# Kernel optimization log

Hardware: AMD Instinct MI355X
Metric: run time of the kernel (lower is better)

The kernel has to match this reference:

```python
import jax, jax.numpy as jnp
from jax import lax

D_MODEL = 2048
BATCH = 2
SEQ = 8192
DEPTH = 4
DEC_BATCH = 16
DEC_SEQ = 64

CHUNK = 64
N_MIXERS = 2
N_RWKV_LAYERS = (DEPTH + 1) // 2
N_GLA_LAYERS = DEPTH // 2
RWKV_HEAD = 64
RWKV_HEADS = D_MODEL // RWKV_HEAD
RWKV_DECAY_LORA = 96
RWKV_AAA_LORA = 96
RWKV_MV_LORA = 64
RWKV_GATE_LORA = 256
RWKV_GN_EPS = 64e-5
GLA_HEADS = 4
GLA_DK = D_MODEL // 2
GLA_DV = D_MODEL
GLA_HEAD_K = GLA_DK // GLA_HEADS
GLA_HEAD_V = GLA_DV // GLA_HEADS
GLA_GATE_RANK = 16
GLA_GATE_NORMALIZER = 16.0
GLA_NORM_EPS = 1e-5
FFN_HIDDEN = 5632
CONV_WIDTH = 3
NORM_EPS = 1e-6


def rmsnorm(x, g):
    xf = x.astype(jnp.float32)
    y = xf * lax.rsqrt(jnp.mean(xf * xf, axis=-1, keepdims=True) + NORM_EPS)
    return y.astype(x.dtype) * g


def _wkv7_step(S, inp):
    r, d, k, v, kk, a = inp
    sa = jnp.einsum('bhvk,bhk->bhv', S, -kk)
    S = S * d[:, :, None, :] + sa[..., None] * (kk * a)[:, :, None, :] + v[..., None] * k[:, :, None, :]
    o = jnp.einsum('bhvk,bhk->bhv', S, r)
    return S, o


def rwkv7_time_mix(x, x_prev, wkv0, v_first, vres, mix, w0, w1, w2, a0, a1, a2,
                   g1, g2, k_k, k_a, r_k, wr, wk, wv, wo, lnx_w, lnx_b):
    B, T, D = x.shape
    H, N = RWKV_HEADS, RWKV_HEAD
    xx = jnp.concatenate([x_prev[:, None, :].astype(x.dtype), x[:, :-1, :]], axis=1) - x
    xr, xw, xk, xv, xa, xg = [x + xx * mix[m] for m in range(6)]
    r = xr @ wr
    w = -jax.nn.softplus(-(w0 + jnp.tanh(xw @ w1) @ w2)) - 0.5
    k = xk @ wk
    v = xv @ wv
    if vres is None:
        v_first = v
    else:
        v0, v1, v2 = vres
        v = v + (v_first - v) * jax.nn.sigmoid(v0 + (xv @ v1) @ v2)
    a = jax.nn.sigmoid(a0 + (xa @ a1) @ a2)
    g = jax.nn.sigmoid(xg @ g1) @ g2
    kk = (k * k_k).reshape(B, T, H, N).astype(jnp.float32)
    kk = kk / jnp.maximum(jnp.sqrt(jnp.sum(kk * kk, axis=-1, keepdims=True)), 1e-12)
    k = k * (1 + (a - 1) * k_a)
    heads = lambda t: t.reshape(B, T, H, N).astype(jnp.float32)
    rh, kh, vh, ah = heads(r), heads(k), heads(v), heads(a)
    dh = jnp.exp(-jnp.exp(heads(w)))
    tmaj = lambda t: jnp.moveaxis(t, 1, 0)
    S, o = lax.scan(_wkv7_step, wkv0.astype(jnp.float32),
                    (tmaj(rh), tmaj(dh), tmaj(kh), tmaj(vh), tmaj(kk), tmaj(ah)))
    o = jnp.moveaxis(o, 0, 1)
    mu = jnp.mean(o, axis=-1, keepdims=True)
    var = jnp.mean(jnp.square(o - mu), axis=-1, keepdims=True)
    o = ((o - mu) * lax.rsqrt(var + RWKV_GN_EPS)).reshape(B, T, D).astype(x.dtype) * lnx_w + lnx_b
    bonus = (jnp.sum(rh * kh * r_k, axis=-1, keepdims=True) * vh).reshape(B, T, D).astype(x.dtype)
    out = ((o + bonus) * g) @ wo
    return out, x[:, -1, :], S.astype(wkv0.dtype), v_first


def gla_chunked(q, k, v, g, S0):
    B, H, T, DK = q.shape
    C = min(CHUNK, T)
    n = T // C
    blk = lambda t: jnp.moveaxis(t.reshape(B, H, n, C, t.shape[-1]), 2, 0)
    causal = jnp.tril(jnp.ones((C, C), dtype=bool))

    def step(S, inp):
        qc, kc, vc, gc = inp
        cum = jnp.cumsum(gc, axis=-2)
        last = cum[:, :, -1:, :]
        qe = qc * jnp.exp(cum)
        ke = kc * jnp.exp(-cum)
        scores = jnp.where(causal, jnp.einsum('bhid,bhjd->bhij', qe, ke), 0.0)
        o = jnp.einsum('bhij,bhjv->bhiv', scores, vc) + jnp.einsum('bhid,bhdv->bhiv', qe, S)
        S = S * jnp.exp(last)[:, :, 0, :, None] + jnp.einsum('bhjd,bhjv->bhdv', kc * jnp.exp(last - cum), vc)
        return S, o

    S, o = lax.scan(step, S0, (blk(q), blk(k), blk(v), blk(g)))
    o = jnp.moveaxis(o, 0, 2).reshape(B, H, T, v.shape[-1])
    return o, S


def gla_time_mix(x, S0, w_in, gk_w2, gk_b, head_norm, wo):
    B, T, D = x.shape
    proj = x @ w_in
    q, k, v, gate, lr = jnp.split(
        proj, [GLA_DK, 2 * GLA_DK, 2 * GLA_DK + GLA_DV, 2 * GLA_DK + 2 * GLA_DV], axis=-1)
    gk = jax.nn.log_sigmoid((lr @ gk_w2 + gk_b).astype(jnp.float32)) / GLA_GATE_NORMALIZER
    hk = lambda t: t.reshape(B, T, GLA_HEADS, GLA_HEAD_K).transpose(0, 2, 1, 3).astype(jnp.float32)
    qh = hk(q) * GLA_HEAD_K ** -0.5
    kh, gh = hk(k), hk(gk)
    vh = v.reshape(B, T, GLA_HEADS, GLA_HEAD_V).transpose(0, 2, 1, 3).astype(jnp.float32)
    o, S = gla_chunked(qh, kh, vh, gh, S0.astype(jnp.float32))
    o = o * lax.rsqrt(jnp.mean(o * o, axis=-1, keepdims=True) + GLA_NORM_EPS)
    o = o.transpose(0, 2, 1, 3).astype(x.dtype) * head_norm
    o = o.reshape(B, T, GLA_DV) * jax.nn.silu(gate)
    return o @ wo, S.astype(S0.dtype)


def conv_ffn(x, conv_state, w_up, conv_w, conv_b, w_down):
    T = x.shape[1]
    u = x @ w_up
    up = jnp.concatenate([conv_state.astype(u.dtype), u], axis=1)
    c = conv_b + sum(conv_w[i] * up[:, i:i + T] for i in range(CONV_WIDTH))
    val, gate = jnp.split(c, 2, axis=-1)
    return (jax.nn.silu(gate) * val) @ w_down, up[:, T:]


def run_trunk(x, shift_st, wkv_st, gla_st, conv_st, prm):
    new_shift, new_wkv, new_gla, new_conv = [], [], [], []
    v_first = None
    for i in range(DEPTH):
        h = rmsnorm(x, prm['norm_mix'][i])
        j = i // N_MIXERS
        if i % N_MIXERS == 0:
            vres = None if j == 0 else (prm['rwkv_v0'][j - 1], prm['rwkv_v1'][j - 1], prm['rwkv_v2'][j - 1])
            out, s_shift, s_wkv, v_first = rwkv7_time_mix(
                h, shift_st[j], wkv_st[j], v_first, vres, prm['rwkv_mix'][j],
                prm['rwkv_w0'][j], prm['rwkv_w1'][j], prm['rwkv_w2'][j],
                prm['rwkv_a0'][j], prm['rwkv_a1'][j], prm['rwkv_a2'][j],
                prm['rwkv_g1'][j], prm['rwkv_g2'][j], prm['rwkv_k_k'][j], prm['rwkv_k_a'][j],
                prm['rwkv_r_k'][j], prm['rwkv_wr'][j], prm['rwkv_wk'][j], prm['rwkv_wv'][j],
                prm['rwkv_wo'][j], prm['rwkv_lnx_w'][j], prm['rwkv_lnx_b'][j])
            new_shift.append(s_shift)
            new_wkv.append(s_wkv)
        else:
            out, s_gla = gla_time_mix(h, gla_st[j], prm['gla_w_in'][j], prm['gla_gk_w2'][j],
                                      prm['gla_gk_b'][j], prm['gla_head_norm'][j], prm['gla_wo'][j])
            new_gla.append(s_gla)
        x = x + out
        h = rmsnorm(x, prm['norm_ffn'][i])
        out, s_conv = conv_ffn(h, conv_st[i], prm['ffn_w_up'][i], prm['ffn_conv_w'][i],
                               prm['ffn_conv_b'][i], prm['ffn_w_down'][i])
        new_conv.append(s_conv)
        x = x + out
    y = rmsnorm(x, prm['norm_final'])
    return y, jnp.stack(new_shift), jnp.stack(new_wkv), jnp.stack(new_gla), jnp.stack(new_conv)


def setup_inputs(seed: int = 0) -> dict:
    key = jax.random.key(seed)
    ks = jax.random.split(key, 40)
    f32 = jnp.float32
    nrm = lambda k, shape, s: jax.random.normal(k, shape, f32) * s
    LA, LB, D, H, N, F2 = N_RWKV_LAYERS, N_GLA_LAYERS, D_MODEL, RWKV_HEADS, RWKV_HEAD, 2 * FFN_HIDDEN
    w_in_cols = 2 * GLA_DK + 2 * GLA_DV + GLA_GATE_RANK
    conv_shift = jnp.zeros((CONV_WIDTH, F2), f32).at[CONV_WIDTH - 1].set(1.0)
    return {
        'x_prompt': nrm(ks[0], (BATCH, SEQ, D), 1.0),
        'x_sample': nrm(ks[1], (DEC_BATCH, DEC_SEQ, D), 1.0),
        'state_rwkv_shift': nrm(ks[2], (LA, DEC_BATCH, D), 1.0),
        'state_rwkv_wkv': nrm(ks[3], (LA, DEC_BATCH, H, N, N), 0.2),
        'state_gla': nrm(ks[4], (LB, DEC_BATCH, GLA_HEADS, GLA_HEAD_K, GLA_HEAD_V), 0.1),
        'state_ffn_conv': nrm(ks[5], (DEPTH, DEC_BATCH, CONV_WIDTH - 1, F2), 1.0),
        'norm_mix': 1.0 + nrm(ks[6], (DEPTH, D), 0.02),
        'norm_ffn': 1.0 + nrm(ks[7], (DEPTH, D), 0.02),
        'norm_final': 1.0 + nrm(ks[8], (D,), 0.02),
        'rwkv_mix': jax.random.uniform(ks[9], (LA, 6, D), f32),
        'rwkv_w0': jax.random.uniform(ks[10], (LA, D), f32, -6.0, -1.0),
        'rwkv_w1': nrm(ks[11], (LA, D, RWKV_DECAY_LORA), D ** -0.5),
        'rwkv_w2': nrm(ks[12], (LA, RWKV_DECAY_LORA, D), 0.1 * RWKV_DECAY_LORA ** -0.5),
        'rwkv_a0': nrm(ks[13], (LA, D), 0.1),
        'rwkv_a1': nrm(ks[14], (LA, D, RWKV_AAA_LORA), D ** -0.5),
        'rwkv_a2': nrm(ks[15], (LA, RWKV_AAA_LORA, D), 0.1 * RWKV_AAA_LORA ** -0.5),
        'rwkv_v0': nrm(ks[16], (LA - 1, D), 0.1),
        'rwkv_v1': nrm(ks[17], (LA - 1, D, RWKV_MV_LORA), D ** -0.5),
        'rwkv_v2': nrm(ks[18], (LA - 1, RWKV_MV_LORA, D), 0.1 * RWKV_MV_LORA ** -0.5),
        'rwkv_g1': nrm(ks[19], (LA, D, RWKV_GATE_LORA), D ** -0.5),
        'rwkv_g2': nrm(ks[20], (LA, RWKV_GATE_LORA, D), RWKV_GATE_LORA ** -0.5),
        'rwkv_k_k': 0.85 + nrm(ks[21], (LA, D), 0.05),
        'rwkv_k_a': 1.0 + nrm(ks[22], (LA, D), 0.05),
        'rwkv_r_k': nrm(ks[23], (LA, H, N), 0.1),
        'rwkv_wr': nrm(ks[24], (LA, D, D), D ** -0.5),
        'rwkv_wk': nrm(ks[25], (LA, D, D), D ** -0.5),
        'rwkv_wv': nrm(ks[26], (LA, D, D), D ** -0.5),
        'rwkv_wo': nrm(ks[27], (LA, D, D), 0.5 * D ** -0.5),
        'rwkv_lnx_w': 1.0 + nrm(ks[28], (LA, D), 0.02),
        'rwkv_lnx_b': nrm(ks[29], (LA, D), 0.01),
        'gla_w_in': nrm(ks[30], (LB, D, w_in_cols), D ** -0.5),
        'gla_gk_w2': nrm(ks[31], (LB, GLA_GATE_RANK, GLA_DK), GLA_GATE_RANK ** -0.5),
        'gla_gk_b': nrm(ks[32], (LB, GLA_DK), 0.1),
        'gla_head_norm': 1.0 + nrm(ks[33], (LB, GLA_HEAD_V), 0.02),
        'gla_wo': nrm(ks[34], (LB, GLA_DV, D), 0.5 * GLA_DV ** -0.5),
        'ffn_w_up': nrm(ks[35], (DEPTH, D, F2), D ** -0.5),
        'ffn_conv_w': conv_shift + nrm(ks[36], (DEPTH, CONV_WIDTH, F2), 0.3),
        'ffn_conv_b': nrm(ks[37], (DEPTH, F2), 0.01),
        'ffn_w_down': nrm(ks[38], (DEPTH, FFN_HIDDEN, D), 0.5 * FFN_HIDDEN ** -0.5),
    }
# ... rest of the reference not shown
```

## Files before the change

kernel.hip:

```cpp
#include <hip/hip_runtime.h>
#include <hip/hip_cooperative_groups.h>
#include <cstdio>
#include <cstdint>
namespace cg = cooperative_groups;

#define LAS __attribute__((address_space(3)))
typedef unsigned short bf16_t;
typedef short bf16x8 __attribute__((ext_vector_type(8)));
typedef float f32x4 __attribute__((ext_vector_type(4)));
typedef float f32x16 __attribute__((ext_vector_type(16)));
typedef unsigned u32x4 __attribute__((ext_vector_type(4)));
typedef unsigned u32x2 __attribute__((ext_vector_type(2)));

constexpr int DM = 2048, MROWS = 17408, MPROMPT = 16384;
constexpr int FH = 5632, F2 = 11264;
constexpr int LDS_BYTES = 147456;
constexpr size_t MiB = 1u << 20;
constexpr size_t WS_WT = 1 * MiB;
constexpr size_t WS_A = 411 * MiB;
constexpr size_t WS_B = 819 * MiB;
constexpr size_t WS_VF = 1227 * MiB;
constexpr size_t WS_END = 1295 * MiB;
constexpr size_t ACT = (size_t)MROWS * DM;
constexpr size_t RW_SZ = (size_t)7168 * 2048 + (size_t)8192 * 256 + (size_t)2048 * 2048;
// ... 197 lines not shown
    __device__ __forceinline__ void operator()(int row, int col, f32x4 a, f32x4 b, int) const {
        store8bf(U + (size_t)row * F2 + col, a, b);
        if (row < MPROMPT) { const int t = row & 8191; if (t >= 8190) { float* p = pconv + ((size_t)((row >> 13) * 2 + (t - 8190))) * F2 + col; *(f32x4*)p = a; *(f32x4*)(p + 4) = b; } }
        else { const int rr = row - MPROMPT, t = rr & 63; if (t >= 62) { float* p = sconv + ((size_t)((rr >> 6) * 2 + (t - 62))) * F2 + col; *(f32x4*)p = a; *(f32x4*)(p + 4) = b; } } } };

__device__ __forceinline__ void tr_item(const float* W, int K, int N, bf16_t* WT, int Kpad, int Npad, float* scr, int item, int lane) {
    const int nblk = Npad / 64, kb = item / nblk, nb = item % nblk, k0 = 64 * kb, n0 = 64 * nb;
    const int n4 = n0 + (lane & 15) * 4;
    f32x4 v[16];
#pragma unroll
    for (int i = 0; i < 16; ++i) { const int k = k0 + 4 * i + (lane >> 4); v[i] = (k < K && n4 < N) ? *(const f32x4*)(W + (size_t)k * N + n4) : (f32x4){0.f, 0.f, 0.f, 0.f}; }
#pragma unroll
    for (int i = 0; i < 16; ++i) { float* d = scr + (4 * i + (lane >> 4)) * 65 + (lane & 15) * 4; d[0] = v[i][0]; d[1] = v[i][1]; d[2] = v[i][2]; d[3] = v[i][3]; }
    asm volatile("s_waitcnt lgkmcnt(0)" ::: "memory");
    const int c = lane & 7;
#pragma unroll
    for (int j = 0; j < 8; ++j) { const int nn = (lane >> 3) + 8 * j; const float* s = scr + (8 * c) * 65 + nn;
        u32x4 o; o.x = cvt_pk_bf16(s[0 * 65], s[1 * 65]); o.y = cvt_pk_bf16(s[2 * 65], s[3 * 65]); o.z = cvt_pk_bf16(s[4 * 65], s[5 * 65]); o.w = cvt_pk_bf16(s[6 * 65], s[7 * 65]);
        *(u32x4*)(WT + (size_t)(n0 + nn) * Kpad + k0 + 8 * c) = o; }
    asm volatile("s_waitcnt lgkmcnt(0)" ::: "memory");
}

struct P { const float* in[39]; float* out; unsigned char* ws; };

__device__ __forceinline__ void row_info(int row, int& t, int& len, int& b, bool& prompt) {
    if (row < MPROMPT) { prompt = true; b = row >> 13; t = row & 8191; len = 8192; }
    else { prompt = false; const int rr = row - MPROMPT; b = rr >> 6; t = rr & 63; len = 64; }
}

__device__ __forceinline__ const float* ldp(const unsigned long long* tab, int i) {
    const unsigned long long v = tab[i];
    const unsigned lo = __builtin_amdgcn_readfirstlane((unsigned)v), hi = __builtin_amdgcn_readfirstlane((unsigned)(v >> 32));
    const __attribute__((address_space(1))) float* g = (const __attribute__((address_space(1))) float*)(((unsigned long long)hi << 32) | lo);
    return (const float*)g;
}
__device__ __forceinline__ void fast_grid_barrier(unsigned* bar, unsigned long long* tab) {
    asm volatile("s_waitcnt vmcnt(0)" ::: "memory");
    __syncthreads();
    if (threadIdx.x == 0) {
        const unsigned G = gridDim.x, grp = blockIdx.x & 7u;
        const unsigned epoch = (unsigned)tab[41] + 1u; tab[41] = epoch;
        const unsigned ngrp = (G - grp + 7u) >> 3, ntop = G < 8u ? G : 8u;
        __builtin_amdgcn_fence(__ATOMIC_RELEASE, "agent");
        asm volatile("s_waitcnt vmcnt(0)" ::: "memory");
        const unsigned old = __hip_atomic_fetch_add(&bar[64u * (1u + grp)], 1u, __ATOMIC_RELAXED, __HIP_MEMORY_SCOPE_AGENT);
        if (old + 1u == epoch * ngrp) (void)__hip_atomic_fetch_add(&bar[0], 1u, __ATOMIC_RELAXED, __HIP_MEMORY_SCOPE_AGENT);
        while (__hip_atomic_load(&bar[0], __ATOMIC_RELAXED, __HIP_MEMORY_SCOPE_AGENT) < epoch * ntop) __builtin_amdgcn_s_sleep(1);
        __builtin_amdgcn_fence(__ATOMIC_ACQUIRE, "agent");
        asm volatile("s_waitcnt vmcnt(0)" ::: "memory");
    }
    __syncthreads();
}
#define IN(k) ldp(tab, (k))
#define OUTP ((float*)ldp(tab, 39))
#define BASES float* X = (float*)ldp(tab, 39); unsigned char* ws_ = (unsigned char*)ldp(tab, 40); bf16_t* WT = (bf16_t*)(ws_ + WS_WT); unsigned char* RA = ws_ + WS_A; unsigned char* RB = ws_ + WS_B; \
    bf16_t* VFIRST = (bf16_t*)(ws_ + WS_VF); LAS unsigned char* ldsl = (LAS unsigned char*)lds; (void)X; (void)WT; (void)RA; (void)RB; (void)VFIRST; (void)ldsl;
#define RWKV_PTRS bf16_t* HB = (bf16_t*)RA; bf16_t* Rb = (bf16_t*)RB; bf16_t* Kb = Rb + ACT; bf16_t* Vb = (jl == 0) ? VFIRST : Kb + ACT; bf16_t* Lb = (bf16_t*)(RB + 204 * MiB); \
    float* DD = (float*)(RB + 240 * MiB); bf16_t* AA = (bf16_t*)RA; bf16_t* VG = AA + ACT; bf16_t* GG = VG + ACT; bf16_t* Y = GG + ACT; \
    bf16_t* W1 = WT + jl * RW_SZ; bf16_t* W2 = W1 + (size_t)7168 * 2048; bf16_t* WO = W2 + (size_t)8192 * 256; \
    (void)HB; (void)Rb; (void)Kb; (void)Vb; (void)Lb; (void)DD; (void)AA; (void)VG; (void)GG; (void)Y; (void)W1; (void)W2; (void)WO;
#define GLA_PTRS bf16_t* H = (bf16_t*)RB; float* LR = (float*)(RB + 68 * MiB); float* O = (float*)(RB + 70 * MiB); bf16_t* Y = (bf16_t*)(RB + 206 * MiB); \
    bf16_t* PROJ = (bf16_t*)RA; bf16_t* QE = (bf16_t*)(RA + 204 * MiB); bf16_t* KDT = (bf16_t*)(RA + 238 * MiB); bf16_t* VT = (bf16_t*)(RA + 272 * MiB); \
    bf16_t* SC = (bf16_t*)(RA + 340 * MiB); float* EL = (float*)(RA + 349 * MiB); bf16_t* GI = WT + GW_OFF + jl * GW_SZ; bf16_t* GO = GI + (size_t)6400 * 2048; \
    (void)H; (void)LR; (void)O; (void)Y; (void)PROJ; (void)QE; (void)KDT; (void)VT; (void)SC; (void)EL; (void)GI; (void)GO;
#define FFN_PTRS bf16_t* H = (bf16_t*)RB; bf16_t* HID = (bf16_t*)(RB + 68 * MiB); bf16_t* U = (bf16_t*)RA; bf16_t* WU = WT + FW_OFF + layer * FW_SZ; bf16_t* WD = WU + (size_t)F2 * 2048; \
    (void)H; (void)HID; (void)U; (void)WU; (void)WD;

__global__ void __launch_bounds__(512, 2) fwd_kernel(P p) {
    extern __shared__ __attribute__((aligned(16))) unsigned char lds[];
    cg::grid_group grid = cg::this_grid();
    const int G = gridDim.x, NGW = G * 8, NT = G * 512;
#define PHASE_IDS int tid = threadIdx.x; asm volatile("" : "+v"(tid)); const int lane = tid & 63; const int wave = __builtin_amdgcn_readfirstlane(tid >> 6); const int gw = blockIdx.x * 8 + wave; const int gtid = blockIdx.x * 512 + tid; (void)lane; (void)gw; (void)gtid;
    unsigned long long* tab = (unsigned long long*)(lds + LDS_BYTES - 512);
    if (threadIdx.x == 0) {
#pragma unroll
        for (int i = 0; i < 39; ++i) tab[i] = (unsigned long long)p.in[i];
        tab[39] = (unsigned long long)p.out; tab[40] = (unsigned long long)p.ws; tab[41] = 0ull;
    }
    __syncthreads();

    {
        PHASE_IDS BASES
        float* scr = (float*)(lds + wave * 16896);
#define TR(src, K, N, dst, Kpad, Npad) do { const int _ni = ((Kpad) / 64) * ((Npad) / 64); for (int it = gw; it < _ni; it += NGW) tr_item((src), (K), (N), (dst), (Kpad), (Npad), scr, it, lane); } while (0)
#pragma unroll 1
        for (int j = 0; j < 2; ++j) {
            bf16_t* W1 = WT + j * RW_SZ; bf16_t* W2 = W1 + (size_t)7168 * 2048; bf16_t* WO = W2 + (size_t)8192 * 256;
            TR(IN(24) + (size_t)j * DM * DM, 2048, 2048, W1, 2048, 2048);
            TR(IN(25) + (size_t)j * DM * DM, 2048, 2048, W1 + (size_t)2048 * 2048, 2048, 2048);
            TR(IN(26) + (size_t)j * DM * DM, 2048, 2048, W1 + (size_t)4096 * 2048, 2048, 2048);
            TR(IN(11) + (size_t)j * DM * 96, 2048, 96, W1 + (size_t)6144 * 2048, 2048, 256);
            TR(IN(14) + (size_t)j * DM * 96, 2048, 96, W1 + (size_t)6400 * 2048, 2048, 256);
            TR(IN(19) + (size_t)j * DM * 256, 2048, 256, W1 + (size_t)6656 * 2048, 2048, 256);
            if (j >= 1) TR(IN(17) + (size_t)(j - 1) * DM * 64, 2048, 64, W1 + (size_t)6912 * 2048, 2048, 256);
            TR(IN(12) + (size_t)j * 96 * DM, 96, 2048, W2, 256, 2048);
            TR(IN(15) + (size_t)j * 96 * DM, 96, 2048, W2 + (size_t)2048 * 256, 256, 2048);
            TR(IN(20) + (size_t)j * 256 * DM, 256, 2048, W2 + (size_t)4096 * 256, 256, 2048);
            if (j >= 1) TR(IN(18) + (size_t)(j - 1) * 64 * DM, 64, 2048, W2 + (size_t)6144 * 256, 256, 2048);
            TR(IN(27) + (size_t)j * DM * DM, 2048, 2048, WO, 2048, 2048);
            bf16_t* GI = WT + GW_OFF + j * GW_SZ; bf16_t* GO = GI + (size_t)6400 * 2048;
            TR(IN(30) + (size_t)j * DM * 6160, 2048, 6160, GI, 2048, 6400);
            TR(IN(34) + (size_t)j * DM * DM, 2048, 2048, GO, 2048, 2048);
        }
#pragma unroll 1
        for (int i = 0; i < 4; ++i) {
            bf16_t* WU = WT + FW_OFF + i * FW_SZ; bf16_t* WD = WU + (size_t)F2 * 2048;
            TR(IN(35) + (size_t)i * DM * F2, 2048, F2, WU, 2048, F2);
            TR(IN(38) + (size_t)i * FH * DM, FH, 2048, WD, FH, 2048);
        }
#undef TR
        const f32x4* xp = (const f32x4*)IN(0); const f32x4* xs = (const f32x4*)IN(1); f32x4* xo = (f32x4*)X;
        const int NP4 = MPROMPT * DM / 4, NA4 = MROWS * DM / 4;
#pragma unroll 4
        for (int i = gtid; i < NA4; i += NT) xo[i] = i < NP4 ? xp[i] : xs[i - NP4];
    }
    grid.sync();

#pragma clang loop unroll(full)
    for (int layer = 0; layer < 4; ++layer) {
        const int jl = layer >> 1;
        if ((layer & 1) == 0) {
            {
                PHASE_IDS BASES RWKV_PTRS
                const float* gmix = IN(6) + (size_t)layer * DM;
                const float* mix = IN(9) + (size_t)jl * 6 * DM;
                const float* sst = IN(2) + (size_t)jl * 16 * DM;
                for (int row = gw; row < MROWS; row += NGW) {
                    int t, len, b; bool prompt; row_info(row, t, len, b, prompt);
                    const f32x4* xr = (const f32x4*)(X + (size_t)row * DM) + lane;
                    f32x4 x[8]; float ss = 0.f;
#pragma unroll
                    for (int q = 0; q < 8; ++q) { x[q] = xr[64 * q]; ss += x[q][0] * x[q][0] + x[q][1] * x[q][1] + x[q][2] * x[q][2] + x[q][3] * x[q][3]; }
                    const float rs = rsqrtf(wave_sum(ss, lane) * (1.f / DM) + 1e-6f);
                    f32x4 hp[8];
                    if (t > 0) {
                        const f32x4* xq = (const f32x4*)(X + (size_t)(row - 1) * DM) + lane; float s2 = 0.f;
#pragma unroll
                        for (int q = 0; q < 8; ++q) { hp[q] = xq[64 * q]; s2 += hp[q][0] * hp[q][0] + hp[q][1] * hp[q][1] + hp[q][2] * hp[q][2] + hp[q][3] * hp[q][3]; }
                        const float rp = rsqrtf(wave_sum(s2, lane) * (1.f / DM) + 1e-6f);
#pragma unroll
                        for (int q = 0; q < 8; ++q) { const f32x4 gg = *((const f32x4*)gmix + lane + 64 * q); hp[q] = hp[q] * rp * gg; }
                    } else if (!prompt) {
#pragma unroll
                        for (int q = 0; q < 8; ++q) hp[q] = *((const f32x4*)(sst + (size_t)b * DM) + lane + 64 * q);
                    } else {
#pragma unroll
                        for (int q = 0; q < 8; ++q) hp[q] = (f32x4){0.f, 0.f, 0.f, 0.f};
                    }
                    const bool lastrow = (t == len - 1);
                    float* shout = OUTP + (prompt ? O_PSHIFT + ((size_t)jl * 2 + b) * DM : O_SSHIFT + ((size_t)jl * 16 + b) * DM);
#pragma unroll
                    for (int q = 0; q < 8; ++q) {
                        const f32x4 gg = *((const f32x4*)gmix + lane + 64 * q);
                        const f32x4 h = x[q] * rs * gg; const f32x4 dlt = hp[q] - h;
                        if (lastrow) *((f32x4*)shout + lane + 64 * q) = h;
#pragma unroll
                        for (int m = 0; m < 6; ++m) {
                            const f32x4 mx = *((const f32x4*)(mix + (size_t)m * DM) + lane + 64 * q);
                            const f32x4 o = h + dlt * mx;
                            u32x2 w; w.x = cvt_pk_bf16(o[0], o[1]); w.y = cvt_pk_bf16(o[2], o[3]);
                            *((u32x2*)(HB + (size_t)m * ACT + (size_t)row * DM) + lane + 64 * q) = w;
                        }
                    }
                }
            }
            fast_grid_barrier((unsigned*)ldp(tab, 40), tab);
            {
                BASES RWKV_PTRS
                pg8::Gemm g{HB, W1, MROWS, jl == 0 ? 6912 : 7168, 2048, 1, ACT * 2};
                pg8::StaticOrder S; S.init(g.M, g.N, G, (int)blockIdx.x, g.K, 1);
                pg8::Epi<FR1> E{FR1{Rb, Kb, Vb, Lb}};
                pg8::gemm_phase(ldsl, g, S, E);
            }
            fast_grid_barrier((unsigned*)ldp(tab, 40), tab);
            {
                BASES RWKV_PTRS
                pg8::Gemm g{Lb, W2, MROWS, jl == 0 ? 6144 : 8192, 256, 2, (size_t)MROWS * 256 * 2};
                pg8::StaticOrder S; S.init(g.M, g.N, G, (int)blockIdx.x, g.K, 1);
                pg8::Epi<FR2> E{FR2{DD, AA, GG, VG, IN(10) + (size_t)jl * DM, IN(13) + (size_t)jl * DM, IN(16) + (size_t)(jl > 0 ? jl - 1 : 0) * DM}};
                pg8::gemm_phase(ldsl, g, S, E);
            }
            fast_grid_barrier((unsigned*)ldp(tab, 40), tab);
            {
                PHASE_IDS BASES RWKV_PTRS
                float* Obuf = (float*)(RA + 272 * MiB); float* RK = (float*)(RB + 204 * MiB); float* DTg = (float*)(RB + 208 * MiB);
                const float* k_k = IN(21) + (size_t)jl * DM; const float* k_a = IN(22) + (size_t)jl * DM; const float* r_k = IN(23) + (size_t)jl * DM;
                const int l32 = lane & 31, hl = lane >> 5;
#define S1_BAR do { asm volatile("s_waitcnt lgkmcnt(0)" ::: "memory"); __builtin_amdgcn_s_barrier(); asm volatile("" ::: "memory"); } while (0)
                const int st = tid >> 3, c0 = (tid & 7) * 8;
                u32x4 pr_, pk_, pv_, pa_, pvf_ = (u32x4){0u, 0u, 0u, 0u}, pvg_ = (u32x4){0u, 0u, 0u, 0u}; f32x4 pd0_, pd1_;
#define S1_FETCH(it) do { const size_t _off = (size_t)(((it) >> 5) * 64 + st) * DM + ((it) & 31) * 64 + c0; \
                    pr_ = *(const u32x4*)(Rb + _off); pk_ = *(const u32x4*)(Kb + _off); pv_ = *(const u32x4*)(Vb + _off); pa_ = *(const u32x4*)(AA + _off); \
                    pd0_ = *(const f32x4*)(DD + _off); pd1_ = *(const f32x4*)(DD + _off + 4); \
// ... 437 lines not shown
                        const int dv = tid; u32x4* vdst = (u32x4*)(VT + (base * 512 + dv) * 64);
#pragma unroll
                        for (int q = 0; q < 8; ++q) {
                            unsigned w[4];
#pragma unroll
                            for (int e = 0; e < 4; ++e) { const unsigned lo = vS[(q * 8 + 2 * e) * 520 + dv], hi = vS[(q * 8 + 2 * e + 1) * 520 + dv]; w[e] = lo | (hi << 16); }
                            vdst[q] = (u32x4){w[0], w[1], w[2], w[3]};
                        }
                    }
                    __syncthreads();
                }
            }
            fast_grid_barrier((unsigned*)ldp(tab, 40), tab);
            {
                PHASE_IDS BASES GLA_PTRS
                float* red = (float*)lds;
                const int l32 = lane & 31, hl = lane >> 5;
#pragma unroll 1
                for (int u = blockIdx.x; u < 1152; u += G) {
                    const bool prompt = u < 128; int b, h, s, cg0, nch, row0;
                    if (prompt) { const int pair = u & 7; b = pair >> 2; h = pair & 3; s = u >> 3; cg0 = b * 128; nch = 128; row0 = b * 8192; }
                    else { const int su = u - 128; b = su >> 6; h = (su >> 4) & 3; s = su & 15; cg0 = 256 + b; nch = 1; row0 = MPROMPT + b * 64; }
                    f32x16 S;
                    if (prompt) {
#pragma unroll
                        for (int i = 0; i < 16; ++i) S[i] = 0.f;
                    } else {
                        const float* s0 = IN(4) + ((((size_t)jl * 16 + b) * 4 + h) * 256) * 512;
#pragma unroll
                        for (int i = 0; i < 16; ++i) S[i] = s0[(size_t)(32 * wave + crow(i, hl)) * 512 + 32 * s + l32];
                    }
                    const int mtw = wave & 1, ksw = wave >> 1;
                    bf16x8 ka[4], vb[4], qf[2][2], scf; f32x4 el[4];
#define GL_LD_Q(cc) do { const size_t _base = (size_t)(cg0 + (cc)) * 4 + h; const int _r0 = row0 + (cc) * 64; const bf16_t* _sc = SC + _base * 4096; \
                        _Pragma("unroll") for (int mt = 0; mt < 2; ++mt) _Pragma("unroll") for (int s2 = 0; s2 < 2; ++s2) { const bf16_t* _pq = QE + ((_base * 8 + wave) * 64 + mt * 32 + l32) * 32 + 16 * s2 + 4 * hl; \
                            const u32x2 _lo = *(const u32x2*)_pq, _hi = *(const u32x2*)(_pq + 8); qf[mt][s2] = __builtin_bit_cast(bf16x8, (u32x4){_lo.x, _lo.y, _hi.x, _hi.y}); } \
                        scf = *(const bf16x8*)(_sc + (mtw * 32 + l32) * 64 + 16 * ksw + 8 * hl); } while (0)
#define GL_LD_E(cc) do { const size_t _base = (size_t)(cg0 + (cc)) * 4 + h; \
                        _Pragma("unroll") for (int g = 0; g < 4; ++g) el[g] = *(const f32x4*)(EL + _base * 256 + 32 * wave + 8 * g + 4 * hl); } while (0)
#define GL_LD_K(cc) do { const size_t _base = (size_t)(cg0 + (cc)) * 4 + h; const bf16_t* _kdt = KDT + _base * 256 * 64; const bf16_t* _vt = VT + _base * 512 * 64; \
                        _Pragma("unroll") for (int ks = 0; ks < 4; ++ks) { ka[ks] = *(const bf16x8*)(_kdt + (32 * wave + l32) * 64 + 16 * ks + 8 * hl); vb[ks] = *(const bf16x8*)(_vt + (32 * s + l32) * 64 + 16 * ks + 8 * hl); } } while (0)
                    GL_LD_Q(0); GL_LD_E(0); GL_LD_K(0);
                    f32x4 osum = (f32x4){0.f, 0.f, 0.f, 0.f}; float* optr = nullptr;
#pragma unroll 1
                    for (int c = 0; c < nch; ++c) {
                        const int r0 = row0 + c * 64; const int cn = (c + 1 < nch) ? c + 1 : c;
                        asm volatile("" : "+v"(scf), "+v"(vb[3]));
                        if (c > 0) *(f32x4*)optr = osum;
                        u32x4 sp0, sp1;
                        sp0.x = cvt_pk_bf16(S[0], S[1]); sp0.y = cvt_pk_bf16(S[2], S[3]); sp0.z = cvt_pk_bf16(S[4], S[5]); sp0.w = cvt_pk_bf16(S[6], S[7]);
                        sp1.x = cvt_pk_bf16(S[8], S[9]); sp1.y = cvt_pk_bf16(S[10], S[11]); sp1.z = cvt_pk_bf16(S[12], S[13]); sp1.w = cvt_pk_bf16(S[14], S[15]);
                        const bf16x8 sb0 = __builtin_bit_cast(bf16x8, sp0), sb1 = __builtin_bit_cast(bf16x8, sp1);
                        const bf16x8 vbw = ksw == 0 ? vb[0] : ksw == 1 ? vb[1] : ksw == 2 ? vb[2] : vb[3];
#pragma unroll
                        for (int i = 0; i < 16; ++i) S[i] *= el[i >> 2][i & 3];
#pragma unroll
                        for (int ks = 0; ks < 4; ++ks) S = __builtin_amdgcn_mfma_f32_32x32x16_bf16(ka[ks], vb[ks], S, 0, 0, 0);
                        GL_LD_E(cn); GL_LD_K(cn);
                        f32x16 oo0, oo1;
#pragma unroll
                        for (int i = 0; i < 16; ++i) { oo0[i] = 0.f; oo1[i] = 0.f; }
                        oo0 = __builtin_amdgcn_mfma_f32_32x32x16_bf16(qf[0][0], sb0, oo0, 0, 0, 0); oo0 = __builtin_amdgcn_mfma_f32_32x32x16_bf16(qf[0][1], sb1, oo0, 0, 0, 0);
                        oo1 = __builtin_amdgcn_mfma_f32_32x32x16_bf16(qf[1][0], sb0, oo1, 0, 0, 0); oo1 = __builtin_amdgcn_mfma_f32_32x32x16_bf16(qf[1][1], sb1, oo1, 0, 0, 0);
                        if (mtw == 0) oo0 = __builtin_amdgcn_mfma_f32_32x32x16_bf16(scf, vbw, oo0, 0, 0, 0); else oo1 = __builtin_amdgcn_mfma_f32_32x32x16_bf16(scf, vbw, oo1, 0, 0, 0);
                        GL_LD_Q(cn);
#pragma unroll
                        for (int q = 0; q < 16; ++q) { red[(wave * 32 + q) * 64 + lane] = oo0[q]; red[(wave * 32 + 16 + q) * 64 + lane] = oo1[q]; }
                        asm volatile("s_waitcnt lgkmcnt(0)" ::: "memory"); __builtin_amdgcn_s_barrier(); asm volatile("" ::: "memory");
                        { const int q = tid >> 4, lg = tid & 15; f32x4 sum = (f32x4){0.f, 0.f, 0.f, 0.f};
#pragma unroll
                          for (int w = 0; w < 8; ++w) sum += *(const f32x4*)(red + (w * 32 + q) * 64 + 4 * lg);
                          const int mt = q >> 4, reg = q & 15, L = 4 * lg; const int i = mt * 32 + crow(reg, L >> 5), dv = L & 31;
                          osum = sum; optr = O + (size_t)(r0 + i) * DM + h * 512 + 32 * s + dv; }
                        asm volatile("s_waitcnt lgkmcnt(0)" ::: "memory"); __builtin_amdgcn_s_barrier(); asm volatile("" ::: "memory");
                    }
                    *(f32x4*)optr = osum;
#undef GL_LD_Q
#undef GL_LD_E
#undef GL_LD_K
                    float* dst = OUTP + (prompt ? O_PGLA + ((((size_t)jl * 2 + b) * 4 + h) * 256) * 512 : O_SGLA + ((((size_t)jl * 16 + b) * 4 + h) * 256) * 512);
#pragma unroll
                    for (int i = 0; i < 16; ++i) dst[(size_t)(32 * wave + crow(i, hl)) * 512 + 32 * s + l32] = S[i];
                }
            }
            fast_grid_barrier((unsigned*)ldp(tab, 40), tab);
            {
                PHASE_IDS BASES GLA_PTRS
                const float* hn = IN(33) + (size_t)jl * 512;
                for (int row = gw; row < MROWS; row += NGW) {
#pragma unroll
                    for (int h = 0; h < 4; ++h) {
                        const float* op = O + (size_t)row * DM + h * 512 + lane * 8;
                        const f32x4 a = *(const f32x4*)op, b = *(const f32x4*)(op + 4);
                        float ss = a[0] * a[0] + a[1] * a[1] + a[2] * a[2] + a[3] * a[3] + b[0] * b[0] + b[1] * b[1] + b[2] * b[2] + b[3] * b[3];
                        const float rs = rsqrtf(wave_sum(ss, lane) * (1.f / 512.f) + 1e-5f);
                        float gt[8]; unpack8(*(const u32x4*)(PROJ + (size_t)row * 6144 + 4096 + h * 512 + lane * 8), gt);
                        const f32x4 n0 = *(const f32x4*)(hn + lane * 8), n1 = *(const f32x4*)(hn + lane * 8 + 4);
                        float y[8];
#pragma unroll
                        for (int i = 0; i < 4; ++i) { y[i] = a[i] * rs * n0[i] * (gt[i] * sigmoidf_(gt[i])); y[4 + i] = b[i] * rs * n1[i] * (gt[4 + i] * sigmoidf_(gt[4 + i])); }
                        *(u32x4*)(Y + (size_t)row * DM + h * 512 + lane * 8) = pack8(y);
                    }
                }
            }
            fast_grid_barrier((unsigned*)ldp(tab, 40), tab);
            {
                BASES GLA_PTRS
                pg8::Gemm g{Y, GO, MROWS, 2048, 2048, 0, 0};
                pg8::StaticOrder S; S.init(g.M, g.N, G, (int)blockIdx.x, g.K, 4);
                pg8::Epi<FRes> E{FRes{X, (float*)(RA + 272 * MiB)}};
                pg8::gemm_phase(ldsl, g, S, E);
                fast_grid_barrier((unsigned*)ldp(tab, 40), tab);
                {
                    PHASE_IDS
                    const float* PART = (const float*)(RA + 272 * MiB); const int ntail = S.nwg - S.nFull;
                    if (S.S > 1) for (int idx = gtid; idx < ntail * 16384; idx += NT) {
                        const int tl = idx >> 14, r = (idx >> 6) & 255, c4 = idx & 63; int pm, pn; S.tile_pmpn(S.nFull + tl, pm, pn);
                        f32x4* xp = (f32x4*)(X + (size_t)(pm * 256 + r) * DM + pn * 256 + c4 * 4); f32x4 acc = *xp;
#pragma unroll
                        for (int part = 0; part < 4; ++part) acc += *(const f32x4*)(PART + (size_t)(part * 32 + tl) * 65536 + r * 256 + c4 * 4);
                        *xp = acc; }
                }
            }
            fast_grid_barrier((unsigned*)ldp(tab, 40), tab);
        }
        {
            { PHASE_IDS BASES FFN_PTRS
            const float* gf = IN(7) + (size_t)layer * DM;
            for (int row = gw; row < MROWS; row += NGW) {
                const f32x4* xr = (const f32x4*)(X + (size_t)row * DM) + lane; f32x4 x[8]; float ss = 0.f;
#pragma unroll
                for (int q = 0; q < 8; ++q) { x[q] = xr[64 * q]; ss += x[q][0] * x[q][0] + x[q][1] * x[q][1] + x[q][2] * x[q][2] + x[q][3] * x[q][3]; }
                const float rs = rsqrtf(wave_sum(ss, lane) * (1.f / DM) + 1e-6f);
#pragma unroll
                for (int q = 0; q < 8; ++q) { const f32x4 gg = *((const f32x4*)gf + lane + 64 * q); const f32x4 h = x[q] * rs * gg;
                    u32x2 w; w.x = cvt_pk_bf16(h[0], h[1]); w.y = cvt_pk_bf16(h[2], h[3]); *((u32x2*)(H + (size_t)row * DM) + lane + 64 * q) = w; }
            } }
            fast_grid_barrier((unsigned*)ldp(tab, 40), tab);
            {
                BASES FFN_PTRS
                pg8::Gemm g{H, WU, MROWS, F2, 2048, 0, 0};
                pg8::StaticOrder S; S.init(g.M, g.N, G, (int)blockIdx.x, g.K, 1);
                pg8::Epi<FUp> E{FUp{U, OUTP + O_PCONV + (size_t)layer * 2 * 2 * F2, OUTP + O_SCONV + (size_t)layer * 16 * 2 * F2}};
                pg8::gemm_phase(ldsl, g, S, E);
            }
            fast_grid_barrier((unsigned*)ldp(tab, 40), tab);
            {
                PHASE_IDS BASES FFN_PTRS
                const float* cw = IN(36) + (size_t)layer * 3 * F2; const float* cb = IN(37) + (size_t)layer * F2;
                const float* cst = IN(5) + (size_t)layer * 16 * 2 * F2;
#pragma unroll 1
                for (int it = gtid; it < 544 * 704; it += NT) {
                    const int rc = it / 704, c8 = it - rc * 704, col = c8 * 8, r0 = rc * 32;
                    int t0, len, b; bool prompt; row_info(r0, t0, len, b, prompt);
                    float wv[3][8], wg[3][8], bv[8], bg[8];
#pragma unroll
                    for (int k = 0; k < 3; ++k) { const f32x4 a = *(const f32x4*)(cw + (size_t)k * F2 + col), a2 = *(const f32x4*)(cw + (size_t)k * F2 + col + 4);
                        const f32x4 g = *(const f32x4*)(cw + (size_t)k * F2 + FH + col), g2 = *(const f32x4*)(cw + (size_t)k * F2 + FH + col + 4);
#pragma unroll
                        for (int i = 0; i < 4; ++i) { wv[k][i] = a[i]; wv[k][4 + i] = a2[i]; wg[k][i] = g[i]; wg[k][4 + i] = g2[i]; } }
                    { const f32x4 a = *(const f32x4*)(cb + col), a2 = *(const f32x4*)(cb + col + 4), g = *(const f32x4*)(cb + FH + col), g2 = *(const f32x4*)(cb + FH + col + 4);
#pragma unroll
                      for (int i = 0; i < 4; ++i) { bv[i] = a[i]; bv[4 + i] = a2[i]; bg[i] = g[i]; bg[4 + i] = g2[i]; } }
                    float v2[8], v1[8], g2_[8], g1_[8];
                    if (t0 > 0) {
                        unpack8(*(const u32x4*)(U + (size_t)(r0 - 2) * F2 + col), v2); unpack8(*(const u32x4*)(U + (size_t)(r0 - 1) * F2 + col), v1);
                        unpack8(*(const u32x4*)(U + (size_t)(r0 - 2) * F2 + FH + col), g2_); unpack8(*(const u32x4*)(U + (size_t)(r0 - 1) * F2 + FH + col), g1_);
                    } else if (!prompt) {
                        const float* s0 = cst + ((size_t)b * 2) * F2 + col; const float* s1 = s0 + F2;
#pragma unroll
                        for (int i = 0; i < 8; ++i) { v2[i] = s0[i]; v1[i] = s1[i]; g2_[i] = s0[FH + i]; g1_[i] = s1[FH + i]; }
                    } else {
#pragma unroll
                        for (int i = 0; i < 8; ++i) { v2[i] = 0.f; v1[i] = 0.f; g2_[i] = 0.f; g1_[i] = 0.f; }
                    }
#pragma unroll 1
                    for (int rb = 0; rb < 32; rb += 8) {
                      u32x4 uv_[8], ug_[8];
#pragma unroll
                      for (int j = 0; j < 8; ++j) { uv_[j] = *(const u32x4*)(U + (size_t)(r0 + rb + j) * F2 + col); ug_[j] = *(const u32x4*)(U + (size_t)(r0 + rb + j) * F2 + FH + col); }
#pragma unroll
                      for (int j = 0; j < 8; ++j) {
                        const int r = rb + j;
                        float v0[8], g0[8];
                        unpack8(uv_[j], v0); unpack8(ug_[j], g0);
                        float y[8];
#pragma unroll
                        for (int i = 0; i < 8; ++i) {
                            const float cv = bv[i] + wv[0][i] * v2[i] + wv[1][i] * v1[i] + wv[2][i] * v0[i];
                            const float cg_ = bg[i] + wg[0][i] * g2_[i] + wg[1][i] * g1_[i] + wg[2][i] * g0[i];
                            y[i] = cg_ * sigmoidf_(cg_) * cv;
                            v2[i] = v1[i]; v1[i] = v0[i]; g2_[i] = g1_[i]; g1_[i] = g0[i];
                        }
                        *(u32x4*)(HID + (size_t)(r0 + r) * FH + col) = pack8(y);
                      }
                    }
                }
            }
            fast_grid_barrier((unsigned*)ldp(tab, 40), tab);
            {
                BASES FFN_PTRS
                pg8::Gemm g{HID, WD, MROWS, 2048, FH, 0, 0};
                pg8::StaticOrder S; S.init(g.M, g.N, G, (int)blockIdx.x, g.K, 4);
                pg8::Epi<FRes> E{FRes{X, (float*)(RA + 272 * MiB)}};
                pg8::gemm_phase(ldsl, g, S, E);
                fast_grid_barrier((unsigned*)ldp(tab, 40), tab);
                {
                    PHASE_IDS
                    const float* PART = (const float*)(RA + 272 * MiB); const int ntail = S.nwg - S.nFull;
                    if (S.S > 1) for (int idx = gtid; idx < ntail * 16384; idx += NT) {
                        const int tl = idx >> 14, r = (idx >> 6) & 255, c4 = idx & 63; int pm, pn; S.tile_pmpn(S.nFull + tl, pm, pn);
                        f32x4* xp = (f32x4*)(X + (size_t)(pm * 256 + r) * DM + pn * 256 + c4 * 4); f32x4 acc = *xp;
#pragma unroll
                        for (int part = 0; part < 4; ++part) acc += *(const f32x4*)(PART + (size_t)(part * 32 + tl) * 65536 + r * 256 + c4 * 4);
                        *xp = acc; }
                }
            }
            fast_grid_barrier((unsigned*)ldp(tab, 40), tab);
        }
    }
    {
        PHASE_IDS BASES
        const float* gn = IN(8);
        for (int row = gw; row < MROWS; row += NGW) {
            f32x4* xr = (f32x4*)(X + (size_t)row * DM) + lane; f32x4 x[8]; float ss = 0.f;
#pragma unroll
            for (int q = 0; q < 8; ++q) { x[q] = xr[64 * q]; ss += x[q][0] * x[q][0] + x[q][1] * x[q][1] + x[q][2] * x[q][2] + x[q][3] * x[q][3]; }
            const float rs = rsqrtf(wave_sum(ss, lane) * (1.f / DM) + 1e-6f);
#pragma unroll
            for (int q = 0; q < 8; ++q) { const f32x4 gg = *((const f32x4*)gn + lane + 64 * q); xr[64 * q] = x[q] * rs * gg; }
        }
    }
}

extern "C" void kernel_launch(void* const* d_in, const int* in_sizes, int n_in, void* d_out, int out_size, void* d_ws, size_t ws_size, hipStream_t stream) {
    static int grid = 0;
    if (grid == 0) {
        if (n_in != 39 || (size_t)out_size != O_TOTAL || ws_size < WS_END) {
            fprintf(stderr, "kernel_launch: unexpected shapes: n_in %d out %d ws %zu (need %zu)\n", n_in, out_size, ws_size, (size_t)WS_END); grid = -1; return; }
        int dev = 0, cus = 0, per_cu = 0;
        (void)hipGetDevice(&dev);
        (void)hipDeviceGetAttribute(&cus, hipDeviceAttributeMultiprocessorCount, dev);
        if (hipFuncSetAttribute((const void*)fwd_kernel, hipFuncAttributeMaxDynamicSharedMemorySize, LDS_BYTES) != hipSuccess) { fprintf(stderr, "kernel_launch: hipFuncSetAttribute failed\n"); grid = -1; return; }
        if (hipOccupancyMaxActiveBlocksPerMultiprocessor(&per_cu, (const void*)fwd_kernel, 512, LDS_BYTES) != hipSuccess || per_cu < 1) { fprintf(stderr, "kernel_launch: occupancy query says %d\n", per_cu); per_cu = 1; }
        (void)hipGetLastError();
        grid = cus * 1;
        if (grid <= 0) grid = 256;
    }
    if (grid < 0) return;
    P prm{};
    for (int i = 0; i < 39; ++i) prm.in[i] = (const float*)d_in[i];
    prm.out = (float*)d_out; prm.ws = (unsigned char*)d_ws;
    (void)hipMemsetAsync(d_ws, 0, 4096, stream);
    void* args[] = {&prm};
    hipError_t e = hipLaunchCooperativeKernel((const void*)fwd_kernel, dim3(grid), dim3(512), args, LDS_BYTES, stream);
    if (e != hipSuccess) fprintf(stderr, "cooperative launch failed: %s (grid %d)\n", hipGetErrorString(e), grid);
}
```

Before: 11.91 ms.

## Defer second-half weight conversion into GLA scan phase on idle blocks

The upfront fp32-to-bf16 weight transpose/conversion is split. Layer-0/1 weights and FFN layers 0-1 are converted before the first grid sync. Layer-2/3 weights are converted during the layer-1 GLA recurrence phase by blocks with index ≥128, which presumably sit idle there because the GLA scan uses only 128 blocks. This hides part of the conversion cost behind the serial recurrence. The risk is that it lengthens that phase if those blocks were not actually idle, and it depends on the grid having at least 256 blocks.

```diff
diff --git a/kernel.hip b/kernel.hip
--- a/kernel.hip
+++ b/kernel.hip
@@ -303,33 +303,32 @@
     {
         PHASE_IDS BASES
         float* scr = (float*)(lds + wave * 16896);
-#define TR(src, K, N, dst, Kpad, Npad) do { const int _ni = ((Kpad) / 64) * ((Npad) / 64); for (int it = gw; it < _ni; it += NGW) tr_item((src), (K), (N), (dst), (Kpad), (Npad), scr, it, lane); } while (0)
-#pragma unroll 1
-        for (int j = 0; j < 2; ++j) {
-            bf16_t* W1 = WT + j * RW_SZ; bf16_t* W2 = W1 + (size_t)7168 * 2048; bf16_t* WO = W2 + (size_t)8192 * 256;
-            TR(IN(24) + (size_t)j * DM * DM, 2048, 2048, W1, 2048, 2048);
-            TR(IN(25) + (size_t)j * DM * DM, 2048, 2048, W1 + (size_t)2048 * 2048, 2048, 2048);
-            TR(IN(26) + (size_t)j * DM * DM, 2048, 2048, W1 + (size_t)4096 * 2048, 2048, 2048);
-            TR(IN(11) + (size_t)j * DM * 96, 2048, 96, W1 + (size_t)6144 * 2048, 2048, 256);
-            TR(IN(14) + (size_t)j * DM * 96, 2048, 96, W1 + (size_t)6400 * 2048, 2048, 256);
-            TR(IN(19) + (size_t)j * DM * 256, 2048, 256, W1 + (size_t)6656 * 2048, 2048, 256);
-            if (j >= 1) TR(IN(17) + (size_t)(j - 1) * DM * 64, 2048, 64, W1 + (size_t)6912 * 2048, 2048, 256);
-            TR(IN(12) + (size_t)j * 96 * DM, 96, 2048, W2, 256, 2048);
-            TR(IN(15) + (size_t)j * 96 * DM, 96, 2048, W2 + (size_t)2048 * 256, 256, 2048);
-            TR(IN(20) + (size_t)j * 256 * DM, 256, 2048, W2 + (size_t)4096 * 256, 256, 2048);
-            if (j >= 1) TR(IN(18) + (size_t)(j - 1) * 64 * DM, 64, 2048, W2 + (size_t)6144 * 256, 256, 2048);
-            TR(IN(27) + (size_t)j * DM * DM, 2048, 2048, WO, 2048, 2048);
-            bf16_t* GI = WT + GW_OFF + j * GW_SZ; bf16_t* GO = GI + (size_t)6400 * 2048;
-            TR(IN(30) + (size_t)j * DM * 6160, 2048, 6160, GI, 2048, 6400);
-            TR(IN(34) + (size_t)j * DM * DM, 2048, 2048, GO, 2048, 2048);
-        }
-#pragma unroll 1
-        for (int i = 0; i < 4; ++i) {
-            bf16_t* WU = WT + FW_OFF + i * FW_SZ; bf16_t* WD = WU + (size_t)F2 * 2048;
-            TR(IN(35) + (size_t)i * DM * F2, 2048, F2, WU, 2048, F2);
-            TR(IN(38) + (size_t)i * FH * DM, FH, 2048, WD, FH, 2048);
-        }
-#undef TR
+#define TR(src, K, N, dst, Kpad, Npad) do { const int _ni = ((Kpad) / 64) * ((Npad) / 64); for (int it = cgw_; it < _ni; it += cngw_) tr_item((src), (K), (N), (dst), (Kpad), (Npad), scr, it, lane); } while (0)
+#define CONVERT_WEIGHTS(JLO, JHI, ILO, IHI, GWV, NGWV) do { const int cgw_ = (GWV), cngw_ = (NGWV); \
+        _Pragma("unroll 1") for (int j = (JLO); j < (JHI); ++j) { \
+            bf16_t* W1 = WT + j * RW_SZ; bf16_t* W2 = W1 + (size_t)7168 * 2048; bf16_t* WO = W2 + (size_t)8192 * 256; \
+            TR(IN(24) + (size_t)j * DM * DM, 2048, 2048, W1, 2048, 2048); \
+            TR(IN(25) + (size_t)j * DM * DM, 2048, 2048, W1 + (size_t)2048 * 2048, 2048, 2048); \
+            TR(IN(26) + (size_t)j * DM * DM, 2048, 2048, W1 + (size_t)4096 * 2048, 2048, 2048); \
+            TR(IN(11) + (size_t)j * DM * 96, 2048, 96, W1 + (size_t)6144 * 2048, 2048, 256); \
+            TR(IN(14) + (size_t)j * DM * 96, 2048, 96, W1 + (size_t)6400 * 2048, 2048, 256); \
+            TR(IN(19) + (size_t)j * DM * 256, 2048, 256, W1 + (size_t)6656 * 2048, 2048, 256); \
+            if (j >= 1) TR(IN(17) + (size_t)(j - 1) * DM * 64, 2048, 64, W1 + (size_t)6912 * 2048, 2048, 256); \
+            TR(IN(12) + (size_t)j * 96 * DM, 96, 2048, W2, 256, 2048); \
+            TR(IN(15) + (size_t)j * 96 * DM, 96, 2048, W2 + (size_t)2048 * 256, 256, 2048); \
+            TR(IN(20) + (size_t)j * 256 * DM, 256, 2048, W2 + (size_t)4096 * 256, 256, 2048); \
+            if (j >= 1) TR(IN(18) + (size_t)(j - 1) * 64 * DM, 64, 2048, W2 + (size_t)6144 * 256, 256, 2048); \
+            TR(IN(27) + (size_t)j * DM * DM, 2048, 2048, WO, 2048, 2048); \
+            bf16_t* GI = WT + GW_OFF + j * GW_SZ; bf16_t* GO = GI + (size_t)6400 * 2048; \
+            TR(IN(30) + (size_t)j * DM * 6160, 2048, 6160, GI, 2048, 6400); \
+            TR(IN(34) + (size_t)j * DM * DM, 2048, 2048, GO, 2048, 2048); \
+        } \
+        _Pragma("unroll 1") for (int i = (ILO); i < (IHI); ++i) { \
+            bf16_t* WU = WT + FW_OFF + i * FW_SZ; bf16_t* WD = WU + (size_t)F2 * 2048; \
+            TR(IN(35) + (size_t)i * DM * F2, 2048, F2, WU, 2048, F2); \
+            TR(IN(38) + (size_t)i * FH * DM, FH, 2048, WD, FH, 2048); \
+        } } while (0)
+        if (G >= 256) CONVERT_WEIGHTS(0, 1, 0, 2, gw, NGW); else CONVERT_WEIGHTS(0, 2, 0, 4, gw, NGW);
         const f32x4* xp = (const f32x4*)IN(0); const f32x4* xs = (const f32x4*)IN(1); f32x4* xo = (f32x4*)X;
         const int NP4 = MPROMPT * DM / 4, NA4 = MROWS * DM / 4;
 #pragma unroll 4
@@ -933,6 +932,10 @@
 #pragma unroll
                     for (int i = 0; i < 16; ++i) dst[(size_t)(32 * wave + crow(i, hl)) * 512 + 32 * s + l32] = S[i];
                 }
+                if (layer == 1 && G >= 256 && (int)blockIdx.x >= 128) {
+                    float* scr = (float*)(lds + wave * 16896);
+                    CONVERT_WEIGHTS(1, 2, 2, 4, ((int)blockIdx.x - 128) * 8 + wave, (G - 128) * 8);
+                }
             }
             fast_grid_barrier((unsigned*)ldp(tab, 40), tab);
             {
@@ -1084,6 +1087,8 @@
     }
 }
 
+#undef TR
+#undef CONVERT_WEIGHTS
 extern "C" void kernel_launch(void* const* d_in, const int* in_sizes, int n_in, void* d_out, int out_size, void* d_ws, size_t ws_size, hipStream_t stream) {
     static int grid = 0;
     if (grid == 0) {
```

Result: no change. 11.86 ms (-0.3%).
